# Kernel tuning notes

Hardware: AMD Instinct MI355X
Metric: run time of the kernel (lower is better)

The kernel has to match this reference:

```python
import math
import jax, jax.numpy as jnp
from jax import lax

D_MODEL = 1024
BATCH = 32
SEQ = 256
DEPTH = 4
DEC_BATCH = 8
DEC_SEQ = 2048

GRID_W = 64
N_EVEN = (DEPTH + 1) // 2
N_ODD = DEPTH // 2
N_DIR = 2
N_MOD = 6
D_FF = 4 * D_MODEL
EPS = 1e-6
POS_BASE = 10000.0
D_A = D_MODEL // 2
S5_GROUP = 16
G_A = D_A // S5_GROUP
P_A = 64
D_B = D_MODEL // 2
H_B = 4
DK_B = D_B // H_B
DV_B = D_B // H_B
CHUNK = 64
CONV_K = 4
CONV_LEFT = (CONV_K - 1) // 2
D_RNN = D_MODEL
LRU_BLOCKS = 4
LRU_BS = D_RNN // LRU_BLOCKS
LRU_C = 8.0
IN_EVEN = 2 * D_A + 4 * D_B + 2 * N_DIR * H_B
IN_ODD = 2 * D_RNN


def rms_norm(x, g):
    xf = x.astype(jnp.float32)
    y = xf * lax.rsqrt(jnp.mean(xf * xf, axis=-1, keepdims=True) + EPS)
    return y * g.astype(jnp.float32)


def modulate(h, shift, scale):
    return h * (1.0 + scale) + shift


def split_cols(x, sizes):
    out, start = [], 0
    for s in sizes:
        out.append(x[..., start:start + s])
        start += s
    return out


def l2norm(x):
    return x * lax.rsqrt(jnp.sum(x * x, axis=-1, keepdims=True) + EPS)


def grid_sincos(n_tokens):
    f32 = jnp.float32
    rows = n_tokens // GRID_W
    row = jnp.repeat(jnp.arange(rows, dtype=f32), GRID_W)
    col = jnp.tile(jnp.arange(GRID_W, dtype=f32), rows)
    n_freq = D_MODEL // 4
    omega = POS_BASE ** (-jnp.arange(n_freq, dtype=f32) / n_freq)
    ar = row[:, None] * omega
    ac = col[:, None] * omega
    return jnp.concatenate([jnp.sin(ar), jnp.cos(ar), jnp.sin(ac), jnp.cos(ac)], axis=-1)


def dwconv_centred(x, w, b):
    L = x.shape[1]
    xp = jnp.pad(x, ((0, 0), (CONV_LEFT, CONV_K - 1 - CONV_LEFT), (0, 0)))
    out = b.astype(jnp.float32)
    for j in range(CONV_K):
        out = out + xp[:, j:j + L] * w[j].astype(jnp.float32)
    return out


def _real_combine(l, r):
    a_l, b_l = l
    a_r, b_r = r
    return a_l * a_r, a_r * b_l + b_r


def linear_scan(a, b, h0, reverse):
    a_cum, h = lax.associative_scan(_real_combine, (a, b), axis=1, reverse=reverse)
    h = h + a_cum * h0[:, None]
    final = h[:, 0] if reverse else h[:, -1]
    return h, final


def _complex_combine(l, r):
    ar_l, ai_l, br_l, bi_l = l
    ar_r, ai_r, br_r, bi_r = r
    return (ar_l * ar_r - ai_l * ai_r,
            ar_l * ai_r + ai_l * ar_r,
            ar_r * br_l - ai_r * bi_l + br_r,
            ar_r * bi_l + ai_r * br_l + bi_r)


def complex_scan(a_re, a_im, b_re, b_im, h0_re, h0_im, reverse):
    A_re, A_im, h_re, h_im = lax.associative_scan(
        _complex_combine, (a_re, a_im, b_re, b_im), axis=1, reverse=reverse)
    h0r = h0_re[:, None]
    h0i = h0_im[:, None]
    h_re = h_re + A_re * h0r - A_im * h0i
    h_im = h_im + A_re * h0i + A_im * h0r
    if reverse:
        return h_re, h_im, h_re[:, 0], h_im[:, 0]
    return h_re, h_im, h_re[:, -1], h_im[:, -1]


def s5_mixer(u, z, lam_re, lam_im, log_dt, b_re, b_im, c_re, c_im, d_skip, h0_re, h0_im):
    f32 = jnp.float32
    bsz, L, _ = u.shape
    uf = u.astype(f32)
    ug = uf.reshape(bsz, L, G_A, S5_GROUP)
    bu_re = jnp.einsum('blgc,gpc->blgp', ug, b_re.astype(f32))
    bu_im = jnp.einsum('blgc,gpc->blgp', ug, b_im.astype(f32))
    y = uf * d_skip.astype(f32)
    finals_re, finals_im = [], []
    for d in range(N_DIR):
        lr = lam_re[d].astype(f32)
        li = lam_im[d].astype(f32)
        dt = jnp.exp(log_dt[d].astype(f32))[:, None]
        mag = jnp.exp(lr * dt)
        ar = mag * jnp.cos(li * dt)
        ai = mag * jnp.sin(li * dt)
        den = lr * lr + li * li
        fr = ((ar - 1.0) * lr + ai * li) / den
        fi = (ai * lr - (ar - 1.0) * li) / den
        br = fr * bu_re - fi * bu_im
        bi = fr * bu_im + fi * bu_re
        shape = br.shape
        h_re, h_im, f_re, f_im = complex_scan(
            jnp.broadcast_to(ar, shape), jnp.broadcast_to(ai, shape), br, bi,
            h0_re[:, d].astype(f32), h0_im[:, d].astype(f32), reverse=(d == 1))
        y = y + (jnp.einsum('blgp,gcp->blgc', h_re, c_re.astype(f32))
                 - jnp.einsum('blgp,gcp->blgc', h_im, c_im.astype(f32))).reshape(bsz, L, D_A)
        finals_re.append(f_re)
        finals_im.append(f_im)
    out = jax.nn.gelu(y) * jax.nn.sigmoid(z.astype(f32))
    return out, jnp.stack(finals_re, axis=1), jnp.stack(finals_im, axis=1)


def gated_delta_chunked(q, k, v, beta, g, S0):
    bsz, L, H, _ = q.shape
    dv = v.shape[-1]
    n = L // CHUNK

    def to_chunks(t):
        return t.reshape(bsz, n, CHUNK, H, -1).transpose(1, 0, 3, 2, 4)

    qc, kc, vc = to_chunks(q), to_chunks(k), to_chunks(v)
    bc = beta.reshape(bsz, n, CHUNK, H).transpose(1, 0, 3, 2)
    gc = jnp.cumsum(g.reshape(bsz, n, CHUNK, H).transpose(1, 0, 3, 2), axis=-1)
    idx = jnp.arange(CHUNK)
    incl = idx[:, None] >= idx[None, :]
    strict = idx[:, None] > idx[None, :]
    decay = jnp.exp(jnp.where(incl, gc[..., :, None] - gc[..., None, :], -jnp.inf))
    kb = kc * bc[..., None]
    vb = vc * bc[..., None]
    lmat = jnp.where(strict, jnp.einsum('nbhcd,nbhed->nbhce', kb, kc) * decay, 0.0)
    a_mat = lmat + jnp.eye(CHUNK, dtype=lmat.dtype)
    rhs = jnp.concatenate([vb, kb * jnp.exp(gc)[..., None]], axis=-1)
    sol = lax.linalg.triangular_solve(a_mat, rhs, left_side=True, lower=True, unit_diagonal=True)
    u_c, w_c = sol[..., :dv], sol[..., dv:]
    qk = jnp.where(incl, jnp.einsum('nbhcd,nbhed->nbhce', qc, kc) * decay, 0.0)

    def step(S, xs):
        q_i, k_i, u_i, w_i, g_i, qk_i = xs
        v_new = u_i - jnp.einsum('bhck,bhkv->bhcv', w_i, S)
        o_i = (jnp.einsum('bhck,bhkv->bhcv', q_i * jnp.exp(g_i)[..., None], S)
               + jnp.einsum('bhce,bhev->bhcv', qk_i, v_new))
        g_last = g_i[..., -1:]
        S = (S * jnp.exp(g_last)[..., None]
             + jnp.einsum('bhck,bhcv->bhkv', k_i * jnp.exp(g_last - g_i)[..., None], v_new))
        return S, o_i

    S_fin, o = lax.scan(step, S0, (qc, kc, u_c, w_c, gc, qk))
    o = o.transpose(1, 0, 3, 2, 4).reshape(bsz, L, H, dv)
    return o, S_fin


def gdn_mixer(q, k, v, z, a_raw, b_raw, conv_w, conv_b, a_log, dt_bias, o_norm, S0):
    f32 = jnp.float32
    bsz, L, _ = q.shape
    qkv = jax.nn.silu(dwconv_centred(jnp.concatenate([q, k, v], axis=-1).astype(f32), conv_w, conv_b))
    qh, kh, vh = split_cols(qkv, (D_B, D_B, D_B))
    qh = l2norm(qh.reshape(bsz, L, H_B, DK_B)) * (DK_B ** -0.5)
    kh = l2norm(kh.reshape(bsz, L, H_B, DK_B))
    vh = vh.reshape(bsz, L, H_B, DV_B)
    a_raw = a_raw.astype(f32).reshape(bsz, L, N_DIR, H_B)
    b_raw = b_raw.astype(f32).reshape(bsz, L, N_DIR, H_B)
    o = 0.0
    finals = []
    for d in range(N_DIR):
        beta = jax.nn.sigmoid(b_raw[:, :, d])
        g = -jnp.exp(a_log[d].astype(f32)) * jax.nn.softplus(a_raw[:, :, d] + dt_bias[d].astype(f32))
        s0 = S0[:, d].astype(f32)
        if d == 0:
            o_d, s_d = gated_delta_chunked(qh, kh, vh, beta, g, s0)
        else:
            rev = lambda t: jnp.flip(t, axis=1)
            o_d, s_d = gated_delta_chunked(rev(qh), rev(kh), rev(vh), rev(beta), rev(g), s0)
            o_d = rev(o_d)
        o = o + o_d
        finals.append(s_d)
    o = rms_norm(o, o_norm) * jax.nn.silu(z.astype(f32).reshape(bsz, L, H_B, DV_B))
    return o.reshape(bsz, L, D_B), jnp.stack(finals, axis=1)


def rglru_mixer(xb, yb, conv_w, conv_b, w_r, b_r, w_i, b_i, lam, h0):
    f32 = jnp.float32
    bsz, L, _ = xb.shape
    x = dwconv_centred(xb.astype(f32), conv_w, conv_b)
    xblk = x.reshape(bsz, L, LRU_BLOCKS, LRU_BS)
    h_sum = 0.0
    finals = []
    for d in range(N_DIR):
        r = jax.nn.sigmoid(jnp.einsum('blni,nij->blnj', xblk, w_r[d].astype(f32)).reshape(bsz, L, D_RNN)
                           + b_r[d].astype(f32))
        i = jax.nn.sigmoid(jnp.einsum('blni,nij->blnj', xblk, w_i[d].astype(f32)).reshape(bsz, L, D_RNN)
                           + b_i[d].astype(f32))
        log_a = -LRU_C * r * jax.nn.softplus(-lam[d].astype(f32))
        a = jnp.exp(log_a)
        b = jnp.sqrt(-jnp.expm1(2.0 * log_a)) * (i * x)
        h, h_fin = linear_scan(a, b, h0[:, d].astype(f32), reverse=(d == 1))
        h_sum = h_sum + h
        finals.append(h_fin)
    return h_sum * jax.nn.gelu(yb.astype(f32)), jnp.stack(finals, axis=1)


def trunk(x, mod, s5_re0, s5_im0, delta0, lru0, p):
    dtype = x.dtype
    fin_re, fin_im, fin_delta, fin_lru = [], [], [], []
    for l in range(DEPTH):
        sh_m, sc_m, gt_m, sh_f, sc_f, gt_f = jnp.split(mod[l][:, None, :], N_MOD, axis=-1)
        h = modulate(rms_norm(x, p['norm_mix_pre'][l]), sh_m, sc_m)
        if l % 2 == 0:
            e = l // 2
            u_a, z_a, q, k, v, z_b, a_raw, b_raw = split_cols(
                h @ p['w_in_even'][e], (D_A, D_A, D_B, D_B, D_B, D_B, N_DIR * H_B, N_DIR * H_B))
            y_a, f_re, f_im = s5_mixer(u_a, z_a, p['s5_lam_re'][e], p['s5_lam_im'][e], p['s5_log_dt'][e],
                                       p['s5_b_re'][e], p['s5_b_im'][e], p['s5_c_re'][e], p['s5_c_im'][e],
# ... rest of the reference not shown
```

## Files before the change

kernel.hip:

```cpp
#include <hip/hip_runtime.h>
#include <hip/hip_cooperative_groups.h>
#include <cstdio>
#include <cstdint>
namespace cg = cooperative_groups;
__device__ __forceinline__ int bid_fresh() { int t = blockIdx.x; asm volatile("" : "+s"(t)); return t; }
__device__ __forceinline__ int grid_fresh() { int t = gridDim.x; asm volatile("" : "+s"(t)); return t; }
__device__ __forceinline__ int tid_fresh(int w) { asm volatile("" : "+s"(w)); int l; asm volatile("v_mbcnt_lo_u32_b32 %0, -1, 0\n\tv_mbcnt_hi_u32_b32 %0, -1, %0" : "=v"(l)); return w * 64 + l; }

namespace pg8 {
#define PG8_LAS __attribute__((address_space(3)))
typedef unsigned short bf16_t;
typedef short bf16x8 __attribute__((ext_vector_type(8)));
typedef float f32x4 __attribute__((ext_vector_type(4)));
typedef unsigned u32x4 __attribute__((ext_vector_type(4)));
typedef unsigned u32x2 __attribute__((ext_vector_type(2)));
constexpr int BM = 256, BK = 64, HALF = 128, HTB = HALF * BK * 2, STAGE_BYTES = 8 * HTB, NXCD = 8, WGM = 8;

__host__ __device__ __forceinline__ int lds_byte(int r, int c) { const int st = (r >> 4) * 2 + (c >> 5), rr = r & 15, cc = c & 31, ob = rr * 64 + cc * 2; return st * 1024 + (ob ^ (((ob >> 9) & 1) << 5)); }
__host__ __device__ __forceinline__ void stage_rc(int b, int& R, int& C) { const int st = b / 1024, sb = b % 1024, swz = sb ^ (((sb >> 9) & 1) << 5); R = (st >> 1) * 16 + swz / 64; C = (st & 1) * 32 + (swz % 64) / 2; }
__host__ __device__ __forceinline__ int perm32(int rho) { const int n = rho >> 4, i = rho & 15; return 8 * (i >> 2) + 4 * n + (i & 3); }

struct Unit { int pm, pn; };
struct Gemm { const bf16_t* A; const bf16_t* Bt; int M, N, K, lda, ablk, ashift, ldb, ksplit; };

// ... 70 lines not shown
            PG8_BAR; PG8_WAIT_L(0); PG8_MMA(1, 0, At, B0); PG8_BAR; PG8_SCHED;
            PG8_STAGE(PG8_SB(0, 1), b2 + hstepB, voffB);
            PG8_WAIT_V(6); PG8_BAR; PG8_MMA(1, 1, At, B1); PG8_BAR;
            PG8_LDB(B0, 1, 0); PG8_SCHED; PG8_LDA(At, 1, 0); PG8_STAGE(PG8_SA(0, 1), a2 + hstepA, voffA);
            PG8_WAIT_L(8); PG8_BAR; PG8_WAIT_L(0); PG8_MMA(0, 0, At, B0); PG8_BAR; PG8_SCHED;
            PG8_LDB(B1, 1, 1); PG8_STAGE(PG8_SB(1, 0), b3, voffB);
            PG8_BAR; PG8_WAIT_L(0); PG8_MMA(0, 1, At, B1); PG8_BAR;
            PG8_LDA(At, 1, 1); PG8_STAGE(PG8_SA(1, 0), a3, voffA);
            PG8_BAR; PG8_WAIT_L(0); PG8_MMA(1, 0, At, B0); PG8_BAR; PG8_SCHED;
            PG8_STAGE(PG8_SB(1, 1), b3 + hstepB, voffB);
            PG8_WAIT_V(6); PG8_BAR; PG8_MMA(1, 1, At, B1); PG8_BAR;
        }
        E(acc, cur, wr, wc, fr, fq);
        if (!has_next) break;
#pragma unroll
        for (int a = 0; a < 2; ++a)
#pragma unroll
            for (int b = 0; b < 2; ++b)
#pragma unroll
                for (int m = 0; m < 4; ++m)
#pragma unroll
                    for (int n = 0; n < 2; ++n) acc[a][b][m][n] = (f32x4){0.f, 0.f, 0.f, 0.f};
        cur = nxt; cA = nA; cB = nB; ++ui;
    }
    PG8_WAIT_V(0);
    if (wr == 0) PG8_BAR;
    PG8_BAR;
#undef PG8_ACOL
#undef PG8_BOFF
#undef PG8_SA
#undef PG8_SB
#undef PG8_STAGE
#undef PG8_LDA
#undef PG8_LDB
#undef PG8_MMA
#undef PG8_WAIT_V
#undef PG8_WAIT_L
#undef PG8_BAR
#undef PG8_SCHED
}
}
#define LAS __attribute__((address_space(3)))
typedef unsigned short bf16;
typedef short bf16x8 __attribute__((ext_vector_type(8)));
typedef float f32x4 __attribute__((ext_vector_type(4)));
typedef unsigned u32x4 __attribute__((ext_vector_type(4)));
typedef unsigned u32x2 __attribute__((ext_vector_type(2)));
constexpr int DM = 1024, MT = 24576, MCTX = 8192, LCTX = 256, LLAT = 2048, NWAVES = 8, NTHR = 512;
constexpr int NPROJ_E = 3072, NB_E = 3328, IN_EVEN_LD = 3088;
constexpr float EPSF = 1e-6f;
constexpr size_t MiB = 1u << 20;
constexpr size_t WS_MOD = 0, MOD_BYTES = 4 * 9 * 6144 * 4, WS_S5F = 1 * MiB, WS_AB = 3 * MiB, WS_W1T = 5 * MiB, WS_W2T = 37 * MiB, WS_WINE = 69 * MiB,
                 WS_WOUTE = 82 * MiB, WS_WINO = 86 * MiB, WS_WOUTO = 94 * MiB, WS_WG = 98 * MiB, WS_H = 102 * MiB, WS_BIG = 150 * MiB, WS_YBUF = 294 * MiB,
                 WS_GATES = 246 * MiB, WS_MIX = 342 * MiB, WS_END = 390 * MiB;
constexpr int LDS_BYTES = 147456;
constexpr size_t OUT_S5RE = 25165824, OUT_S5IM = OUT_S5RE + 262144, OUT_DELTA = OUT_S5IM + 262144, OUT_LRU = OUT_DELTA + 8388608;

struct Params { const float* in[40]; float* out; unsigned char* ws; };
enum { I_XP = 0, I_XS, I_S5RE, I_S5IM, I_SDELTA, I_SLRU, I_C, I_CCTX, I_WADA, I_BADA, I_NMIXPRE, I_NMIXPOST, I_NMLPPRE, I_NMLPPOST, I_WMLPIN, I_WMLPOUT, I_WINE, I_WOUTE,
       I_LAMRE, I_LAMIM, I_LOGDT, I_BRE, I_BIM, I_CRE, I_CIM, I_S5D, I_GCONVW, I_GCONVB, I_GALOG, I_GDTB, I_GONORM, I_WINO, I_WOUTO, I_LCONVW, I_LCONVB, I_LWR, I_LBR, I_LWI, I_LBI, I_LLAM };

typedef __bf16 bf2_t __attribute__((ext_vector_type(2)));
typedef float f2_t __attribute__((ext_vector_type(2)));
__device__ __forceinline__ unsigned pk2(float lo, float hi) { const bf2_t v = __builtin_convertvector((f2_t){lo, hi}, bf2_t); return __builtin_bit_cast(unsigned, v); }
__device__ __forceinline__ unsigned f2bf(float f) { return pk2(f, f) & 0xffffu; }
__device__ __forceinline__ float bflo(unsigned w) { return __builtin_bit_cast(float, w << 16); }
__device__ __forceinline__ float bfhi(unsigned w) { return __builtin_bit_cast(float, w & 0xffff0000u); }
__device__ __forceinline__ float bf2f(bf16 b) { return __builtin_bit_cast(float, (unsigned)b << 16); }
__device__ __forceinline__ float sigmoidf_(float x) { return __builtin_amdgcn_rcpf(1.0f + __expf(-x)); }
__device__ __forceinline__ float siluf_(float x) { return x * sigmoidf_(x); }
__device__ __forceinline__ float softplusf_(float x) { return fmaxf(x, 0.f) + __logf(1.0f + __expf(-fabsf(x))); }
__device__ __forceinline__ float geluf_(float x) { const float y = 0.7978845608028654f * (x + 0.044715f * x * x * x); const float t = 1.0f - 2.0f * __builtin_amdgcn_rcpf(__expf(2.0f * y) + 1.0f); return 0.5f * x * (1.0f + t); }
__device__ __forceinline__ float shfl_i(float v, int srclane) { return __builtin_bit_cast(float, __builtin_amdgcn_ds_bpermute(srclane << 2, __builtin_bit_cast(int, v))); }
__device__ __forceinline__ float wave_sum(float v, int lane) {
#pragma unroll
    for (int o = 1; o < 64; o <<= 1) v += shfl_i(v, lane ^ o);
    return v;
}
#define LDS_WAIT() asm volatile("s_waitcnt lgkmcnt(0)" ::: "memory")
#define WAVE_SYNC() do { asm volatile("s_waitcnt lgkmcnt(0)" ::: "memory"); __builtin_amdgcn_wave_barrier(); } while (0)
__device__ __forceinline__ f32x4 mfma16(bf16x8 a, bf16x8 b, f32x4 c) { return __builtin_amdgcn_mfma_f32_16x16x32_bf16(a, b, c, 0, 0, 0); }


#define XB_TMO      128
#define XB_XCNT(j)  (256  + 64 * (j))
#define XB_XSUB(j)  (1280 + 64 * (j))
#define XB_XGEN(j)  (2304 + 64 * (j))
#define XB_TOP      3328
#define XB_TOPGEN   3392
#define XCD_BAR_WORDS 3456
#define XB_SPIN_CAP (1u << 18)
constexpr size_t WS_BAR = 960 * 1024; constexpr int LDS_BARST = LDS_BYTES - 16;
__device__ __forceinline__ unsigned xb_ld(unsigned* p)              { return __hip_atomic_load(p, __ATOMIC_RELAXED, __HIP_MEMORY_SCOPE_AGENT); }
__device__ __forceinline__ unsigned xb_add(unsigned* p, unsigned v) { return __hip_atomic_fetch_add(p, v, __ATOMIC_RELAXED, __HIP_MEMORY_SCOPE_AGENT); }
__device__ __forceinline__ unsigned xb_xcc_id() { return (unsigned)__builtin_amdgcn_s_getreg((3 << 11) | 20) & 0xFu; }
#define XB_SPIN(cond, bar) do { unsigned _sp = 0; while (cond) { __builtin_amdgcn_s_sleep(1); \
    if ((++_sp & 255u) == 0u) { if (xb_ld(&(bar)[XB_TMO])) break; if (_sp > XB_SPIN_CAP) { atomicAdd(&(bar)[XB_TMO], 1u); break; } } } } while (0)
__device__ __forceinline__ void xcd_barrier_complete(unsigned* bar, unsigned x, unsigned& nloc, unsigned& nx) {
    const unsigned G = gridDim.x;
    unsigned sum, cnt, mine, sp = 0u;
    for (;;) {
        sum = 0u; cnt = 0u; mine = 0u;
#pragma unroll
        for (unsigned j = 0; j < 16; ++j) { const unsigned c = xb_ld(&bar[XB_XCNT(j)]); sum += c; cnt += (c > 0u) ? 1u : 0u; mine = (j == x) ? c : mine; }
        if (sum == G) break;
        __builtin_amdgcn_s_sleep(1);
        if ((++sp & 255u) == 0u) { if (xb_ld(&bar[XB_TMO])) break; if (sp > XB_SPIN_CAP) { atomicAdd(&bar[XB_TMO], 1u); break; } }
// ... 99 lines not shown
__device__ __forceinline__ void phase_rownorm(int wid0, const Params& P, int first, const bf16* obuf, const float* modg, int goff, const float* gpost, int has_next, const float* gpre, const float* mods, int soff, bf16* H) {
    const int tid = tid_fresh(wid0), lane = tid & 63, wave = tid >> 6;
    const int gw = bid_fresh() * NWAVES + wave, NGW = grid_fresh() * NWAVES;
    float* X = P.out;
    for (int m = gw; m < MT; m += NGW) {
        const int modrow = m < MCTX ? 0 : 1 + ((m - MCTX) >> 11);
        const float* mr = modg + (size_t)modrow * 6144; const float* ms = mods + (size_t)modrow * 6144;
        f32x4 x[4];
        if (first) {
            if (m < MCTX) {
#pragma unroll
                for (int j = 0; j < 4; ++j) x[j] = *(const f32x4*)(P.in[I_XP] + (size_t)m * DM + lane * 4 + 256 * j);
            } else {
                const int t = (m - MCTX) & 2047; const float prow = (float)(t >> 6), pcol = (float)(t & 63);
                f32x4 om;
#pragma unroll
                for (int e = 0; e < 4; ++e) om[e] = exp2f(-(float)(lane * 4 + e) * (13.287712379549449f / 256.0f));
#pragma unroll
                for (int j = 0; j < 4; ++j) { x[j] = *(const f32x4*)(P.in[I_XS] + (size_t)(m - MCTX) * DM + lane * 4 + 256 * j);
#pragma unroll
                    for (int e = 0; e < 4; ++e) { const float a = (j < 2 ? prow : pcol) * om[e]; x[j][e] += (j & 1) ? cosf(a) : sinf(a); } }
            }
        } else {
            u32x2 ov[4]; float ss = 0.f;
#pragma unroll
            for (int j = 0; j < 4; ++j) { x[j] = *(const f32x4*)(X + (size_t)m * DM + lane * 4 + 256 * j); ov[j] = *(const u32x2*)(obuf + (size_t)m * DM + lane * 4 + 256 * j); }
#pragma unroll
            for (int j = 0; j < 4; ++j) { const float a = bflo(ov[j].x), b = bfhi(ov[j].x), c = bflo(ov[j].y), d = bfhi(ov[j].y); ss += (a * a + b * b) + (c * c + d * d); }
            const float rs = rsqrtf(wave_sum(ss, lane) * (1.0f / DM) + EPSF);
#pragma unroll
            for (int j = 0; j < 4; ++j) { const f32x4 g4 = *(const f32x4*)(gpost + lane * 4 + 256 * j), gt = *(const f32x4*)(mr + goff + lane * 4 + 256 * j);
                f32x4 o4 = (f32x4){bflo(ov[j].x), bfhi(ov[j].x), bflo(ov[j].y), bfhi(ov[j].y)};
                x[j] += gt * (o4 * rs * g4); }
        }
#pragma unroll
        for (int j = 0; j < 4; ++j) *(f32x4*)(X + (size_t)m * DM + lane * 4 + 256 * j) = x[j];
        if (has_next) {
            float ss = 0.f;
#pragma unroll
            for (int j = 0; j < 4; ++j) ss += (x[j][0] * x[j][0] + x[j][1] * x[j][1]) + (x[j][2] * x[j][2] + x[j][3] * x[j][3]);
            const float rs = rsqrtf(wave_sum(ss, lane) * (1.0f / DM) + EPSF);
#pragma unroll
            for (int j = 0; j < 4; ++j) { const f32x4 g4 = *(const f32x4*)(gpre + lane * 4 + 256 * j), sh = *(const f32x4*)(ms + soff + lane * 4 + 256 * j), sc = *(const f32x4*)(ms + soff + 1024 + lane * 4 + 256 * j);
                const f32x4 h4 = (x[j] * rs * g4) * (sc + 1.0f) + sh;
                u32x2 w; w.x = pk2(h4[0], h4[1]); w.y = pk2(h4[2], h4[3]);
                *(u32x2*)(H + (size_t)m * DM + lane * 4 + 256 * j) = w; }
        }
    }
}

using pg8::Unit;
template <int ACT  > struct EpiBf16 {
    bf16* O; int ldc; float* AB;
    __device__ __forceinline__ void operator()(const f32x4 (&acc)[2][2][4][2], const Unit& u, int wr, int wc, int fr, int fq) const {
        const int row0 = u.pm * 256 + wr * 64 + fr, col0 = u.pn * 256 + wc * 32 + 8 * fq;
        if (AB && u.pn * 256 >= ldc) {
            if (wc == 0 && fq < 2) {
#pragma unroll
                for (int ai = 0; ai < 2; ++ai)
#pragma unroll
                    for (int m = 0; m < 4; ++m) { float* p = AB + (size_t)(row0 + ai * 128 + m * 16) * 16 + 8 * fq; *(f32x4*)p = acc[ai][0][m][0]; *(f32x4*)(p + 4) = acc[ai][0][m][1]; }
            }
            return;
        }
#pragma unroll
        for (int ai = 0; ai < 2; ++ai)
#pragma unroll
            for (int m = 0; m < 4; ++m) { bf16* rowp = O + (size_t)(row0 + ai * 128 + m * 16) * ldc + col0;
#pragma unroll
                for (int bj = 0; bj < 2; ++bj) { f32x4 v0 = acc[ai][bj][m][0], v1 = acc[ai][bj][m][1];
                    if (ACT == 1) {
#pragma unroll
                        for (int j = 0; j < 4; ++j) { const float a = fmaxf(v0[j], 0.f), b = fmaxf(v1[j], 0.f); v0[j] = a * a; v1[j] = b * b; } }
                    u32x4 w; w.x = pk2(v0[0], v0[1]); w.y = pk2(v0[2], v0[3]); w.z = pk2(v1[0], v1[1]); w.w = pk2(v1[2], v1[3]);
                    *(u32x4*)(rowp + bj * 128) = w; } }
    }
};
struct EpiSplit {
    bf16* O0; long stride;
    __device__ __forceinline__ void operator()(const f32x4 (&acc)[2][2][4][2], const Unit& u, int wr, int wc, int fr, int fq) const {
        const int row0 = u.pm * 256 + wr * 64 + fr, col0 = (u.pn >> 1) * 256 + wc * 32 + 8 * fq; bf16* O = O0 + (long)(u.pn & 1) * stride;
#pragma unroll
        for (int ai = 0; ai < 2; ++ai)
#pragma unroll
            for (int m = 0; m < 4; ++m) { bf16* rowp = O + (size_t)(row0 + ai * 128 + m * 16) * DM + col0;
#pragma unroll
                for (int bj = 0; bj < 2; ++bj) { const f32x4 v0 = acc[ai][bj][m][0], v1 = acc[ai][bj][m][1];
                    u32x4 w; w.x = pk2(v0[0], v0[1]); w.y = pk2(v0[2], v0[3]); w.z = pk2(v1[0], v1[1]); w.w = pk2(v1[2], v1[3]);
                    *(u32x4*)(rowp + bj * 128) = w; } }
    }
};
struct EpiGates {
    unsigned* G; const bf16* X; const float* br; const float* bi; const float* lam;
    __device__ __forceinline__ void operator()(const f32x4 (&acc)[2][2][4][2], const Unit& u, int wr, int wc, int fr, int fq) const {
        const int row0 = u.pm * 256 + wr * 64 + fr, ch0 = u.pn * 128 + wc * 32 + 8 * fq;
#pragma unroll
        for (int n = 0; n < 2; ++n) {
            const f32x4 vbr = *(const f32x4*)(br + ch0 + 4 * n), vbi = *(const f32x4*)(bi + ch0 + 4 * n), l4 = *(const f32x4*)(lam + ch0 + 4 * n);
            f32x4 vsp;
#pragma unroll
            for (int e = 0; e < 4; ++e) vsp[e] = -8.0f * softplusf_(-l4[e]);
#pragma unroll
            for (int ai = 0; ai < 2; ++ai)
#pragma unroll
                for (int m = 0; m < 4; ++m) { const size_t row = (size_t)(row0 + ai * 128 + m * 16);
                    const u32x2 xv = *(const u32x2*)(X + row * DM + ch0 + 4 * n);
                    const float xs[4] = {bflo(xv.x), bfhi(xv.x), bflo(xv.y), bfhi(xv.y)};
                    u32x4 w;
#pragma unroll
                    for (int e = 0; e < 4; ++e) { const float r = sigmoidf_(acc[ai][0][m][n][e] + vbr[e]), ig = sigmoidf_(acc[ai][1][m][n][e] + vbi[e]);
                        const float la = r * vsp[e]; const float a_ = __expf(la); const float b = __builtin_amdgcn_sqrtf(fmaxf(1.0f - a_ * a_, 0.f)) * ig * xs[e];
                        w[e] = pk2(la * 1.4426950408889634f, b); }
                    *(u32x4*)(G + row * DM + ch0 + 4 * n) = w; }
        }
    }
};
constexpr int S5_WLDS = 12800, BU_P = 132, HS_P = 136;
struct S5Dir { float ar, ai; bf16x8 Bf[8]; };
__device__ __forceinline__ void s5_dir_setup(const Params& P, int e, int d, int g, int lane, float& ar, float& ai, bf16x8 (&Bf)[8], bool needB) {
    const int quad = lane >> 4, l15 = lane & 15;
    const float dt = __expf(P.in[I_LOGDT][(e * 2 + d) * 32 + g]);
    const float lr = P.in[I_LAMRE][((e * 2 + d) * 32 + g) * 64 + lane], li = P.in[I_LAMIM][((e * 2 + d) * 32 + g) * 64 + lane];
    const float mag = expf(lr * dt); ar = mag * cosf(li * dt); ai = mag * sinf(li * dt);
    const float den = lr * lr + li * li;
    const float fr = ((ar - 1.0f) * lr + ai * li) / den, fi = (ai * lr - (ar - 1.0f) * li) / den;
    if (needB) {
#pragma unroll
        for (int nt = 0; nt < 8; ++nt) { const int col = 16 * nt + l15, p = col & 63;
// ... 56 lines not shown
}
__device__ __forceinline__ void s5_task_main(const Params& P, LAS unsigned char* wl, int lane, int e, int sub, int g) {
    const bf16* proj = (const bf16*)(P.ws + WS_BIG); float* ybuf = (float*)(P.ws + WS_YBUF); bf16* mixout = (bf16*)(P.ws + WS_MIX);
    const bool lat = sub >= 32; const int q = sub - 32, b = lat ? (q >> 3) : sub, seg = lat ? (q & 7) : 0;
    const int m0 = lat ? MCTX + b * LLAT + seg * 256 : sub * 256;
    bf16x8 Cf[4]; s5_c_setup(P, e, g, lane, Cf);
    const float dsk = P.in[I_S5D][e * 512 + g * 16 + (lane & 15)];
#pragma unroll 1
    for (int d = 0; d < 2; ++d) {
        float ar, ai; bf16x8 Bf[8]; s5_dir_setup(P, e, d, g, lane, ar, ai, Bf, true);
        float hr = 0.f, hi = 0.f;
        if (lat && ((d == 0 && seg == 0) || (d == 1 && seg == 7))) { const size_t si = ((((size_t)b * 2 + e) * 2 + d) * 32 + g) * 64 + lane; hr = P.in[I_S5RE][si]; hi = P.in[I_S5IM][si]; }
        const int ymode = d == 0 ? 0 : (lat ? 1 : 2);
        s5_scan_seg(P, wl, lane, d, g, m0, ar, ai, Bf, Cf, hr, hi, 0, ymode, proj, ybuf, mixout, dsk);
        if (!lat) { const size_t si = ((((size_t)b * 2 + e) * 2 + d) * 32 + g) * 64 + lane; P.out[OUT_S5RE + si] = hr; P.out[OUT_S5IM + si] = hi; }
        else { float* F = (float*)(P.ws + WS_S5F) + ((((size_t)d * 64 + q) * 32 + g) * 64 + lane) * 2; F[0] = hr; F[1] = hi; }
    }
}
__device__ __forceinline__ void s5_task_corr(const Params& P, LAS unsigned char* wl, int lane, int e, int q, int g) {
    const bf16* proj = (const bf16*)(P.ws + WS_BIG); float* ybuf = (float*)(P.ws + WS_YBUF); bf16* mixout = (bf16*)(P.ws + WS_MIX);
    const int b = q >> 3, seg = q & 7, m0 = MCTX + b * LLAT + seg * 256;
    bf16x8 Cf[4]; s5_c_setup(P, e, g, lane, Cf);
    bf16x8 Bf[8];
#pragma unroll
    for (int i = 0; i < 8; ++i) Bf[i] = (bf16x8){0, 0, 0, 0, 0, 0, 0, 0};
    const float* Fb = (const float*)(P.ws + WS_S5F);
#pragma unroll 1
    for (int d = 0; d < 2; ++d) {
        float ar, ai; s5_dir_setup(P, e, d, g, lane, ar, ai, Bf, false);
        float pr = ar, pi = ai;
#pragma unroll
        for (int i = 0; i < 8; ++i) { const float nr = pr * pr - pi * pi, ni = 2.0f * pr * pi; pr = nr; pi = ni; }
        float hr = 0.f, hi = 0.f;
        const int cnt = d == 0 ? seg : 7 - seg;
        for (int i = 0; i < cnt; ++i) { const int sj = d == 0 ? i : 7 - i; const float* F = Fb + ((((size_t)d * 64 + b * 8 + sj) * 32 + g) * 64 + lane) * 2;
            const float nr = pr * hr - pi * hi + F[0], ni = pr * hi + pi * hr + F[1]; hr = nr; hi = ni; }
        if (cnt > 0) s5_scan_seg(P, wl, lane, d, g, m0, ar, ai, Bf, Cf, hr, hi, 1, 1, proj, ybuf, mixout, 0.f);
    }
    __builtin_amdgcn_wave_barrier();
    for (int i = lane; i < 256 * 16; i += 64) { const size_t m = (size_t)(m0 + (i >> 4)); const int ch = g * 16 + (i & 15);
        const float v = ybuf[m * 512 + ch]; const float z = bf2f(proj[m * NPROJ_E + 512 + ch]);
        mixout[m * DM + ch] = (bf16)f2bf(geluf_(v) * sigmoidf_(z)); }
}

#ifndef REP_A
#define REP_A 1
#endif
#ifndef REP_B
#define REP_B 1
#endif
#ifndef REP_C
#define REP_C 1
#endif
#define LDS_BARRIER() do { asm volatile("s_waitcnt lgkmcnt(0)" ::: "memory"); __builtin_amdgcn_s_barrier(); asm volatile("" ::: "memory"); } while (0)
constexpr int G_Q = 0, G_K = 17408, G_V = 34816, G_KT = 52224, G_LM = 70656, G_QK = 89088, G_ST = 98304, G_SM = 133120;
constexpr int P128 = 136, P64 = 72, LMP = 68;
__device__ __forceinline__ bf16x8 ld_split8(const LAS bf16* p) {
    const u32x2 a = *(const LAS u32x2*)p, b = *(const LAS u32x2*)(p + 16);
    return __builtin_bit_cast(bf16x8, (u32x4){a.x, a.y, b.x, b.y});
}
__device__ __forceinline__ bf16x8 pack_acc2(const f32x4& a, const f32x4& b) { return __builtin_bit_cast(bf16x8, (u32x4){pk2(a[0], a[1]), pk2(a[2], a[3]), pk2(b[0], b[1]), pk2(b[2], b[3])}); }
__device__ __forceinline__ void gdn_chain(int wid0, const Params& P, LAS unsigned char* lds, int e, int s, int hd, int dir) {
    const int tid = tid_fresh(wid0), lane = tid & 63, w = __builtin_amdgcn_readfirstlane(tid >> 6), quad = lane >> 4, l15 = lane & 15;
    const bool lat = s >= 32; const int b = lat ? s - 32 : s; const int L = lat ? LLAT : LCTX; const int m0 = lat ? MCTX + b * LLAT : s * LCTX;
    const bf16* proj = (const bf16*)(P.ws + WS_BIG); const float* AB = (const float*)(P.ws + WS_AB);
    bf16* Odir = (bf16*)(P.ws + WS_H) + (size_t)dir * MT * 512;
    int zv; asm volatile("v_mov_b32 %0, 0" : "=v"(zv));
    lds += zv;
    LAS bf16* Qs = (LAS bf16*)(lds + G_Q); LAS bf16* Ks = (LAS bf16*)(lds + G_K); LAS bf16* Vs = (LAS bf16*)(lds + G_V); LAS bf16* KT = (LAS bf16*)(lds + G_KT);
    LAS float* Lm = (LAS float*)(lds + G_LM); LAS bf16* VNT = (LAS bf16*)(lds + G_LM); LAS bf16* QKs = (LAS bf16*)(lds + G_QK); LAS bf16* ST = (LAS bf16*)(lds + G_ST);
    LAS bf16* TM = (LAS bf16*)(lds + G_ST); LAS bf16* TT = TM + 64 * P64; LAS bf16* LR = TT + 64 * P64;
    LAS float* rq = (LAS float*)(lds + G_SM); LAS float* rk = rq + 64; LAS float* gcs = rq + 128; LAS float* betas = rq + 192; LAS float* egs = rq + 256; LAS float* kes = rq + 320;
    f32x4 Sacc[8];
    const size_t sbase = ((((size_t)b * 2 + e) * 2 + dir) * 4 + hd) * 16384;
#pragma unroll
    for (int mt = 0; mt < 8; ++mt) Sacc[mt] = (f32x4){0.f, 0.f, 0.f, 0.f};
    if (lat) { const float* sp = P.in[I_SDELTA] + sbase + (size_t)(quad * 4) * 128 + 16 * w + l15;
#pragma unroll
        for (int mt = 0; mt < 8; ++mt)
#pragma unroll
            for (int jj = 0; jj < 4; ++jj) Sacc[mt][jj] = sp[(16 * mt + jj) * 128]; }
    for (int i = tid; i < 2 * 64 * P64 / 2; i += NTHR) ((LAS unsigned*)TM)[i] = 0u;
    const float alog_e = __expf(P.in[I_GALOG][(e * 2 + dir) * 4 + hd]), dtb = P.in[I_GDTB][(e * 2 + dir) * 4 + hd];
    const int nchunk = L / 64;
    unsigned xqk[19]; bf16 xv[19]; float ab_a = 0.f, ab_b = 0.f;
#define GDN_LOAD(ci_) do { const int tid_ = tid_fresh(wid0); const int dd_ = tid_ & 127, tq_ = __builtin_amdgcn_readfirstlane(tid_ >> 7); \
        const int c0_ = dir ? L - 64 * ((ci_) + 1) : 64 * (ci_); const int tb_ = c0_ + tq_ * 16; \
        _Pragma("unroll") for (int k = 0; k < 19; ++k) { const int t = tb_ - 1 + k; const bool ok = (t >= 0) && (t < L); const bf16* rowp = proj + (size_t)(m0 + (ok ? t : tb_)) * NPROJ_E + 1024 + hd * 128 + dd_; \
            const unsigned a = rowp[0], bq = rowp[512]; const bf16 c = rowp[1024]; xqk[k] = ok ? (a | (bq << 16)) : 0u; xv[k] = ok ? c : (bf16)0; } \
        if (w == 0) { const int ln_ = tid_ & 63; const size_t m_ = (size_t)(m0 + c0_ + (dir ? 63 - ln_ : ln_)); ab_a = AB[m_ * 16 + dir * 4 + hd]; ab_b = AB[m_ * 16 + 8 + dir * 4 + hd]; } } while (0)
    GDN_LOAD(0);
#pragma unroll 1
    for (int ci = 0; ci < nchunk; ++ci) {
        const int tid = tid_fresh(wid0), lane = tid & 63, quad = lane >> 4, l15 = lane & 15;
        const int c0 = dir ? L - 64 * (ci + 1) : 64 * ci;
        LDS_BARRIER();
#ifndef NO_A
        const float cur_a = ab_a, cur_b = ab_b;
        { const int dd = tid & 127, tq = __builtin_amdgcn_readfirstlane(tid >> 7);
#pragma unroll
          for (int part = 0; part < 3; ++part) { const int ccol = part * 512 + hd * 128 + dd;
              const float* cw = P.in[I_GCONVW] + (size_t)e * 4 * 1536 + ccol; const float w0 = cw[0], w1 = cw[1536], w2 = cw[3072], w3 = cw[4608], cb = P.in[I_GCONVB][e * 1536 + ccol];
              LAS bf16* dst = part == 0 ? Qs : (part == 1 ? Ks : Vs);
#pragma unroll
              for (int n = 0; n < 16; ++n) {
                  float x0, x1, x2, x3;
                  if (part == 0) { x0 = bflo(xqk[n]); x1 = bflo(xqk[n + 1]); x2 = bflo(xqk[n + 2]); x3 = bflo(xqk[n + 3]); }
                  else if (part == 1) { x0 = bfhi(xqk[n]); x1 = bfhi(xqk[n + 1]); x2 = bfhi(xqk[n + 2]); x3 = bfhi(xqk[n + 3]); }
                  else { x0 = bf2f(xv[n]); x1 = bf2f(xv[n + 1]); x2 = bf2f(xv[n + 2]); x3 = bf2f(xv[n + 3]); }
                  const float v = cb + w0 * x0 + w1 * x1 + w2 * x2 + w3 * x3;
                  const int nn = tq * 16 + n; const int r = dir ? 63 - nn : nn;
                  dst[r * P128 + dd] = (bf16)f2bf(siluf_(v)); } } }
        if (ci + 1 < nchunk) GDN_LOAD(ci + 1);
#endif
        LDS_BARRIER();
#pragma unroll 1
        for (int repB = 0; repB < REP_B; ++repB)
        { const int rowid = tid >> 2, part = tid & 3; LAS bf16* src = (rowid < 64 ? Qs : Ks) + (rowid & 63) * P128 + part * 32;
          float ss = 0.f;
#pragma unroll
          for (int i = 0; i < 4; ++i) { const u32x4 v = *(const LAS u32x4*)(src + 8 * i);
#pragma unroll
              for (int j = 0; j < 4; ++j) { const float a = bflo(v[j]), c = bfhi(v[j]); ss += a * a + c * c; } }
          ss += shfl_i(ss, lane ^ 1); ss += shfl_i(ss, lane ^ 2);
          if (part == 0) { if (rowid < 64) rq[rowid] = rsqrtf(ss + EPSF) * 0.08838834764831845f; else rk[rowid - 64] = rsqrtf(ss + EPSF); }
          if (w == 0) { const int t = c0 + (dir ? 63 - lane : lane); const size_t m = (size_t)(m0 + t);
              const float araw = cur_a, braw = cur_b;
              const float gg = -alog_e * softplusf_(araw + dtb);
              float gc = gg;
#pragma unroll
              for (int o = 1; o < 64; o <<= 1) { const float t2 = shfl_i(gc, (lane - o) & 63); if (lane >= o) gc += t2; }
              const float glast = shfl_i(gc, 63);
              gcs[lane] = gc; betas[lane] = sigmoidf_(braw); egs[lane] = __expf(gc); kes[lane] = __expf(glast - gc);
              if (lane == 0) rq[384] = __expf(glast); } }
        LDS_BARRIER();
#ifndef NO_C
#pragma unroll 1
        for (int repC = 0; repC < REP_C; ++repC)
        { const int mt = w & 3; const bool isq = w >= 4; LAS bf16* src = isq ? Qs : Ks;
          bf16x8 a[4];
#pragma unroll
          for (int ks = 0; ks < 4; ++ks) a[ks] = *(const LAS bf16x8*)(src + (16 * mt + l15) * P128 + 32 * ks + quad * 8);
#pragma unroll 1
          for (int nt = 0; nt < 4; ++nt) { f32x4 acc = (f32x4){0.f, 0.f, 0.f, 0.f};
#pragma unroll
              for (int ks = 0; ks < 4; ++ks) { const bf16x8 bb = *(const LAS bf16x8*)(Ks + (16 * nt + l15) * P128 + 32 * ks + quad * 8); acc = mfma16(a[ks], bb, acc); }
              const int j = 16 * nt + l15; const float rkj = rk[j], gcj = gcs[j];
              f32x4 lv;
#pragma unroll
              for (int jj = 0; jj < 4; ++jj) { const int i = 16 * mt + quad * 4 + jj; const float dec = __expf(fminf(gcs[i] - gcj, 0.f));
                  lv[jj] = (i > j) ? acc[jj] * rk[i] * rkj * betas[i] * dec : 0.f;
                  if (isq) QKs[i * P64 + j] = (bf16)f2bf((i >= j) ? acc[jj] * rq[i] * rkj * dec : 0.f); }
              if (!isq) { *(LAS f32x4*)(Lm + j * LMP + 16 * mt + quad * 4) = lv;
#pragma unroll
                  for (int jj = 0; jj < 4; ++jj) LR[(16 * mt + quad * 4 + jj) * P64 + j] = (bf16)f2bf(nt < mt ? lv[jj] : 0.f); } }
          const int dd = tid & 127, tq = tid >> 7;
          unsigned pw[8];
#pragma unroll
          for (int n = 0; n < 16; n += 2) { const int i0 = tq * 16 + n; const float v0 = bf2f(Ks[i0 * P128 + dd]) * rk[i0] * kes[i0], v1 = bf2f(Ks[(i0 + 1) * P128 + dd]) * rk[i0 + 1] * kes[i0 + 1]; pw[n >> 1] = pk2(v0, v1); }
          *(LAS u32x4*)(KT + dd * P64 + tq * 16) = (u32x4){pw[0], pw[1], pw[2], pw[3]};
          *(LAS u32x4*)(KT + dd * P64 + tq * 16 + 8) = (u32x4){pw[4], pw[5], pw[6], pw[7]}; }
#endif
        LDS_BARRIER();
        { const int i = tid >> 3, c0k = (tid & 7) * 16; const float sc = rk[i] * betas[i] * egs[i];
#pragma unroll
// ... 166 lines not shown
                LRU_LD1(gb, pb, yb, t0 + 16);
                LRU_CP1(ga, pa, ya, t0);
                if (t0 + 32 < L) { LRU_LD1(ga, pa, ya, t0 + 32); }
                LRU_CP1(gb, pb, yb, t0 + 16);
            }
        }
        if (!lat) P.out[OUT_LRU + (((size_t)b * 2 + o) * 2 + d) * 1024 + ch] = h;
    }
}
#ifdef PROBE_DUP_GEMM
#define DUPG(x) GSYNC(); x
#else
#define DUPG(x)
#endif
typedef const __attribute__((address_space(4))) Params* KParams;
__device__ __forceinline__ Params load_params(KParams q) { Params r;
#pragma unroll
    for (int i = 0; i < 40; ++i) r.in[i] = q->in[i];
    r.out = q->out; r.ws = q->ws; return r; }
#define FRESH() const int G = grid_fresh(), bid = bid_fresh(); (void)G; (void)bid; KParams pk_ = (KParams)__builtin_amdgcn_kernarg_segment_ptr(); asm volatile("" : "+s"(pk_)); const Params P = load_params(pk_); unsigned char* ws = P.ws; \
    const float* mod = (const float*)(ws + WS_MOD); bf16* H = (bf16*)(ws + WS_H); bf16* BIG = (bf16*)(ws + WS_BIG); bf16* MIX = (bf16*)(ws + WS_MIX); (void)mod; (void)H; (void)BIG; (void)MIX;
#define GSYNC() do { KParams pb_ = (KParams)__builtin_amdgcn_kernarg_segment_ptr(); asm volatile("" : "+s"(pb_)); xcd_barrier(wid0, (unsigned*)(pb_->ws + WS_BAR), lds); } while (0)
__global__ void __launch_bounds__(NTHR, 2) fwd_kernel(Params Parg) {
    extern __shared__ __attribute__((aligned(16))) unsigned char lds_raw[];
    LAS unsigned char* lds = (LAS unsigned char*)lds_raw;
    cg::grid_group grid = cg::this_grid();
    const int wid0 = __builtin_amdgcn_readfirstlane(threadIdx.x >> 6);
    if (threadIdx.x < 4) ((LAS unsigned*)(lds + LDS_BARST))[threadIdx.x] = 0u;
    __syncthreads();
    if (threadIdx.x == 0) (void)xb_add((unsigned*)(Parg.ws + WS_BAR) + XB_XCNT(xb_xcc_id()), 1u);

    { FRESH(); phase_prologue(wid0, P, lds); }
    if (grid_fresh() == 0) grid.sync();
    GSYNC();
#ifdef PROBE_DUP_PRO
    { FRESH(); phase_prologue(wid0, P, lds); }
    GSYNC();
#endif
    { FRESH(); phase_modreduce(wid0, P); }
    GSYNC();
#ifdef PROBE_SYNC
#pragma unroll 1
    for (int i = 0; i < 40; ++i) GSYNC();
#endif
#pragma unroll 1
    for (int l = 0; l < 4; ++l) {
        { FRESH(); const float* modl = mod + (size_t)l * 9 * 6144;
        phase_rownorm(wid0, P, l == 0, MIX, modl - 9 * 6144, 5 * 1024, P.in[I_NMLPPOST] + (l > 0 ? (l - 1) * 1024 : 0), 1, P.in[I_NMIXPRE] + l * 1024, modl, 0, H); }
        GSYNC();
        const int eo = l >> 1;
        {
            FRESH();
            pg8::Gemm g; pg8::StaticOrder S; EpiBf16<0> E;
            if ((l & 1) == 0) { g = pg8::Gemm{H, (const bf16*)(ws + WS_WINE) + (size_t)eo * NB_E * 1024, MT, NB_E, 1024, 1024, 0, 0, 1024, 0}; E = EpiBf16<0>{BIG, NPROJ_E, (float*)(ws + WS_AB)}; }
            else { g = pg8::Gemm{H, (const bf16*)(ws + WS_WINO) + (size_t)eo * 2048 * 1024, MT, 2048, 1024, 1024, 0, 0, 1024, 0}; E = EpiBf16<0>{BIG, 2048, nullptr}; }
            S.init(g.M, g.N, G, bid);
            pg8::gemm_phase(wid0, lds, g, S, E); DUPG(pg8::gemm_phase(wid0, lds, g, S, E);)
        }
        GSYNC();
        if ((l & 1) == 0) {
#ifdef PROBE_DUP_MIX
#pragma unroll 1
            for (int rep = 0; rep < 2; ++rep) { { FRESH(); phase_mix_even(wid0, P, lds, eo, rep == 0 ? 3 : PROBE_DUP_MIX); } GSYNC(); }
#else
            { FRESH(); phase_mix_even(wid0, P, lds, eo); }
            GSYNC();
#endif
            { FRESH(); phase_fin_even(wid0, P, lds, eo); }
            GSYNC();
        } else {
            { FRESH(); phase_conv_odd(wid0, P, eo); }
            GSYNC();
#ifdef PROBE_DUP_CONV
            { FRESH(); phase_conv_odd(wid0, P, eo); }
            GSYNC();
#endif
#pragma unroll 1
            for (int d = 0; d < 2; ++d) {
                { FRESH();
                pg8::Gemm g{H, (const bf16*)(ws + WS_WG) + (size_t)(eo * 2 + d) * 2048 * 256, MT, 2048, 256, 1024, 1, 1, 256, 0};
                EpiGates E{(unsigned*)(ws + WS_GATES), H, P.in[I_LBR] + (eo * 2 + d) * 1024, P.in[I_LBI] + (eo * 2 + d) * 1024, P.in[I_LLAM] + (eo * 2 + d) * 1024};
                pg8::StaticOrder S; S.init(g.M, g.N, G, bid);
                pg8::gemm_phase(wid0, lds, g, S, E); DUPG(pg8::gemm_phase(wid0, lds, g, S, E);) }
                GSYNC();
                { FRESH(); phase_lru_scan(wid0, P, eo, d); }
#ifdef PROBE_DUP_LRU0
                if (d == 0) { GSYNC(); FRESH(); phase_lru_scan(wid0, P, eo, d); }
#endif
                GSYNC();
            }
        }
        {
            FRESH();
            pg8::Gemm g{MIX, (const bf16*)(ws + ((l & 1) ? WS_WOUTO : WS_WOUTE)) + (size_t)eo * 1024 * 1024, MT, 1024, 1024, 1024, 0, 0, 1024, 0};
            EpiBf16<0> E{BIG, 1024, nullptr}; pg8::StaticOrder S; S.init(g.M, g.N, G, bid);
            pg8::gemm_phase(wid0, lds, g, S, E); DUPG(pg8::gemm_phase(wid0, lds, g, S, E);)
        }
        GSYNC();
        { FRESH(); const float* modl = mod + (size_t)l * 9 * 6144;
        phase_rownorm(wid0, P, 0, BIG, modl, 2 * 1024, P.in[I_NMIXPOST] + l * 1024, 1, P.in[I_NMLPPRE] + l * 1024, modl, 3 * 1024, H); }
        GSYNC();
        {
            FRESH();
            pg8::Gemm g{H, (const bf16*)(ws + WS_W1T) + (size_t)l * 4096 * 1024, MT, 4096, 1024, 1024, 0, 0, 1024, 0};
            EpiBf16<1> E{BIG, 4096, nullptr}; pg8::StaticOrder S; S.init(g.M, g.N, G, bid);
            pg8::gemm_phase(wid0, lds, g, S, E); DUPG(pg8::gemm_phase(wid0, lds, g, S, E);)
        }
        GSYNC();
        {
            FRESH();
            pg8::Gemm g{BIG, (const bf16*)(ws + WS_W2T) + (size_t)l * 1024 * 4096, MT, 1024, 4096, 4096, 0, 0, 4096, 0};
            EpiBf16<0> E{MIX, 1024, nullptr}; pg8::StaticOrder S; S.init(g.M, g.N, G, bid);
            pg8::gemm_phase(wid0, lds, g, S, E); DUPG(pg8::gemm_phase(wid0, lds, g, S, E);)
        }
        GSYNC();
    }
    { FRESH();
    phase_rownorm(wid0, P, 0, MIX, mod + (size_t)3 * 9 * 6144, 5 * 1024, P.in[I_NMLPPOST] + 3 * 1024, 0, P.in[I_NMIXPRE], mod, 0, H); }
}

extern "C" void kernel_launch(void* const* d_in, const int* in_sizes, int n_in, void* d_out, int out_size, void* d_ws, size_t ws_size, hipStream_t stream) {
    static int grid = 0;
    if (grid == 0) {
        if (n_in != 40 || ws_size < WS_END) { fprintf(stderr, "kernel_launch: expected 40 inputs and >= %zu bytes of workspace (got %d, %zu)\n", (size_t)WS_END, n_in, ws_size); grid = -1; return; }
        int dev = 0, cus = 0, per_cu = 0;
        if (hipGetDevice(&dev) != hipSuccess || hipDeviceGetAttribute(&cus, hipDeviceAttributeMultiprocessorCount, dev) != hipSuccess) { grid = -1; return; }
        if (hipFuncSetAttribute((const void*)fwd_kernel, hipFuncAttributeMaxDynamicSharedMemorySize, LDS_BYTES) != hipSuccess) { fprintf(stderr, "kernel_launch: hipFuncSetAttribute failed\n"); grid = -1; return; }
        if (hipOccupancyMaxActiveBlocksPerMultiprocessor(&per_cu, (const void*)fwd_kernel, NTHR, LDS_BYTES) != hipSuccess || per_cu < 1) per_cu = 1;
        (void)hipGetLastError();
        grid = cus * per_cu; if (grid > 256) grid = 256;
    }
    if (grid < 0) return;
    (void)hipMemsetAsync((char*)d_ws + WS_BAR, 0, 16384, stream);
    Params p{};
    for (int i = 0; i < 40; ++i) p.in[i] = (const float*)d_in[i];
    p.out = (float*)d_out; p.ws = (unsigned char*)d_ws;
    void* args[] = {&p};
    hipError_t e = hipLaunchCooperativeKernel((const void*)fwd_kernel, dim3(grid), dim3(NTHR), args, LDS_BYTES, stream);
    if (e != hipSuccess) fprintf(stderr, "cooperative launch failed: %s (grid %d)\n", hipGetErrorString(e), grid);
}
```

Before: 5.432 ms.

## Hoist DeltaNet short conv into separate grid phase using GEMM-epilogue halo rows

The width-4 centred short conv on q/k/v moves out of the sequential per-chunk DeltaNet scan into its own grid-wide phase that rewrites the projection buffer in place. Each 64-row chunk's boundary rows are saved to a halo buffer by the input-projection GEMM epilogue, so the in-place conv can still read the neighbour rows it overwrites. The DeltaNet loader then does plain vectorised 16-byte loads into LDS instead of strided scalar loads with conv arithmetic. This takes the conv work off the latency-bound scan path, at the cost of an extra grid sync and an extra read/write pass over the q/k/v columns.

```diff
diff --git a/kernel.hip b/kernel.hip
--- a/kernel.hip
+++ b/kernel.hip
@@ -146,7 +146,7 @@
 constexpr size_t MiB = 1u << 20;
 constexpr size_t WS_MOD = 0, MOD_BYTES = 4 * 9 * 6144 * 4, WS_S5F = 1 * MiB, WS_AB = 3 * MiB, WS_W1T = 5 * MiB, WS_W2T = 37 * MiB, WS_WINE = 69 * MiB,
                  WS_WOUTE = 82 * MiB, WS_WINO = 86 * MiB, WS_WOUTO = 94 * MiB, WS_WG = 98 * MiB, WS_H = 102 * MiB, WS_BIG = 150 * MiB, WS_YBUF = 294 * MiB,
-                 WS_GATES = 246 * MiB, WS_MIX = 342 * MiB, WS_END = 390 * MiB;
+                 WS_GATES = 246 * MiB, WS_MIX = 342 * MiB, WS_HALO = 390 * MiB, WS_END = 390 * MiB + 384 * 3 * 1536 * 2;
 constexpr int LDS_BYTES = 147456;
 constexpr size_t OUT_S5RE = 25165824, OUT_S5IM = OUT_S5RE + 262144, OUT_DELTA = OUT_S5IM + 262144, OUT_LRU = OUT_DELTA + 8388608;
 
@@ -352,6 +352,7 @@
 using pg8::Unit;
 template <int ACT  > struct EpiBf16 {
     bf16* O; int ldc; float* AB;
+    bf16* HALO;
     __device__ __forceinline__ void operator()(const f32x4 (&acc)[2][2][4][2], const Unit& u, int wr, int wc, int fr, int fq) const {
         const int row0 = u.pm * 256 + wr * 64 + fr, col0 = u.pn * 256 + wc * 32 + 8 * fq;
         if (AB && u.pn * 256 >= ldc) {
@@ -373,7 +374,10 @@
 #pragma unroll
                         for (int j = 0; j < 4; ++j) { const float a = fmaxf(v0[j], 0.f), b = fmaxf(v1[j], 0.f); v0[j] = a * a; v1[j] = b * b; } }
                     u32x4 w; w.x = pk2(v0[0], v0[1]); w.y = pk2(v0[2], v0[3]); w.z = pk2(v1[0], v1[1]); w.w = pk2(v1[2], v1[3]);
-                    *(u32x4*)(rowp + bj * 128) = w; } }
+                    *(u32x4*)(rowp + bj * 128) = w;
+                    if (ACT == 0 && HALO && u.pn >= 4 && u.pn < 10 && ((m == 3 && fr == 15) || (m == 0 && fr < 2))) {
+                        const int r = row0 + ai * 128 + m * 16; const int which = (m == 3) ? 0 : 1 + fr;
+                        *(u32x4*)(HALO + ((size_t)(r >> 6) * 3 + which) * 1536 + (col0 + bj * 128 - 1024)) = w; } } }
     }
 };
 struct EpiSplit {
@@ -536,6 +540,27 @@
 #ifndef REP_C
 #define REP_C 1
 #endif
+__device__ __forceinline__ void phase_conv_even(int wid0, const Params& P, int e) {
+    const int tid = tid_fresh(wid0), lane = tid & 63, wave = tid >> 6;
+    const int gw = bid_fresh() * NWAVES + wave, NGW = grid_fresh() * NWAVES;
+    bf16* proj = (bf16*)(P.ws + WS_BIG); const bf16* HALO = (const bf16*)(P.ws + WS_HALO);
+    for (int it = gw; it < 384 * 24; it += NGW) {
+        const int c = it / 24, cgp = it % 24, ccol = cgp * 64 + lane;
+        const int r0 = c * 64;
+        const bool lat = r0 >= MCTX; const int t0 = lat ? ((r0 - MCTX) & 2047) : (r0 & 255); const int L = lat ? LLAT : LCTX;
+        bf16* base = proj + (size_t)r0 * NPROJ_E + 1024 + ccol;
+        bf16 x[67];
+#pragma unroll
+        for (int i = 0; i < 64; ++i) x[i + 1] = base[(size_t)i * NPROJ_E];
+        x[0] = (t0 > 0) ? HALO[((size_t)(c - 1) * 3 + 0) * 1536 + ccol] : (bf16)0;
+        x[65] = (t0 + 64 < L) ? HALO[((size_t)(c + 1) * 3 + 1) * 1536 + ccol] : (bf16)0;
+        x[66] = (t0 + 64 < L) ? HALO[((size_t)(c + 1) * 3 + 2) * 1536 + ccol] : (bf16)0;
+        const float* cw = P.in[I_GCONVW] + (size_t)e * 4 * 1536 + ccol; const float w0 = cw[0], w1 = cw[1536], w2 = cw[3072], w3 = cw[4608], cb = P.in[I_GCONVB][e * 1536 + ccol];
+#pragma unroll
+        for (int i = 0; i < 64; ++i) { const float v = cb + w0 * bf2f(x[i]) + w1 * bf2f(x[i + 1]) + w2 * bf2f(x[i + 2]) + w3 * bf2f(x[i + 3]);
+            base[(size_t)i * NPROJ_E] = (bf16)f2bf(siluf_(v)); }
+    }
+}
 #define LDS_BARRIER() do { asm volatile("s_waitcnt lgkmcnt(0)" ::: "memory"); __builtin_amdgcn_s_barrier(); asm volatile("" ::: "memory"); } while (0)
 constexpr int G_Q = 0, G_K = 17408, G_V = 34816, G_KT = 52224, G_LM = 70656, G_QK = 89088, G_ST = 98304, G_SM = 133120;
 constexpr int P128 = 136, P64 = 72, LMP = 68;
@@ -567,11 +592,10 @@
     for (int i = tid; i < 2 * 64 * P64 / 2; i += NTHR) ((LAS unsigned*)TM)[i] = 0u;
     const float alog_e = __expf(P.in[I_GALOG][(e * 2 + dir) * 4 + hd]), dtb = P.in[I_GDTB][(e * 2 + dir) * 4 + hd];
     const int nchunk = L / 64;
-    unsigned xqk[19]; bf16 xv[19]; float ab_a = 0.f, ab_b = 0.f;
-#define GDN_LOAD(ci_) do { const int tid_ = tid_fresh(wid0); const int dd_ = tid_ & 127, tq_ = __builtin_amdgcn_readfirstlane(tid_ >> 7); \
-        const int c0_ = dir ? L - 64 * ((ci_) + 1) : 64 * (ci_); const int tb_ = c0_ + tq_ * 16; \
-        _Pragma("unroll") for (int k = 0; k < 19; ++k) { const int t = tb_ - 1 + k; const bool ok = (t >= 0) && (t < L); const bf16* rowp = proj + (size_t)(m0 + (ok ? t : tb_)) * NPROJ_E + 1024 + hd * 128 + dd_; \
-            const unsigned a = rowp[0], bq = rowp[512]; const bf16 c = rowp[1024]; xqk[k] = ok ? (a | (bq << 16)) : 0u; xv[k] = ok ? c : (bf16)0; } \
+    u32x4 xr[6]; float ab_a = 0.f, ab_b = 0.f;
+#define GDN_LOAD(ci_) do { const int tid_ = tid_fresh(wid0); const int c0_ = dir ? L - 64 * ((ci_) + 1) : 64 * (ci_); \
+        _Pragma("unroll") for (int k = 0; k < 6; ++k) { const int p_ = tid_ + 512 * k, part_ = p_ >> 10, row_ = (p_ & 1023) >> 4, pc_ = p_ & 15; \
+            xr[k] = *(const u32x4*)(proj + (size_t)(m0 + c0_ + row_) * NPROJ_E + 1024 + part_ * 512 + hd * 128 + pc_ * 8); } \
         if (w == 0) { const int ln_ = tid_ & 63; const size_t m_ = (size_t)(m0 + c0_ + (dir ? 63 - ln_ : ln_)); ab_a = AB[m_ * 16 + dir * 4 + hd]; ab_b = AB[m_ * 16 + 8 + dir * 4 + hd]; } } while (0)
     GDN_LOAD(0);
 #pragma unroll 1
@@ -581,20 +605,10 @@
         LDS_BARRIER();
 #ifndef NO_A
         const float cur_a = ab_a, cur_b = ab_b;
-        { const int dd = tid & 127, tq = __builtin_amdgcn_readfirstlane(tid >> 7);
-#pragma unroll
-          for (int part = 0; part < 3; ++part) { const int ccol = part * 512 + hd * 128 + dd;
-              const float* cw = P.in[I_GCONVW] + (size_t)e * 4 * 1536 + ccol; const float w0 = cw[0], w1 = cw[1536], w2 = cw[3072], w3 = cw[4608], cb = P.in[I_GCONVB][e * 1536 + ccol];
-              LAS bf16* dst = part == 0 ? Qs : (part == 1 ? Ks : Vs);
-#pragma unroll
-              for (int n = 0; n < 16; ++n) {
-                  float x0, x1, x2, x3;
-                  if (part == 0) { x0 = bflo(xqk[n]); x1 = bflo(xqk[n + 1]); x2 = bflo(xqk[n + 2]); x3 = bflo(xqk[n + 3]); }
-                  else if (part == 1) { x0 = bfhi(xqk[n]); x1 = bfhi(xqk[n + 1]); x2 = bfhi(xqk[n + 2]); x3 = bfhi(xqk[n + 3]); }
-                  else { x0 = bf2f(xv[n]); x1 = bf2f(xv[n + 1]); x2 = bf2f(xv[n + 2]); x3 = bf2f(xv[n + 3]); }
-                  const float v = cb + w0 * x0 + w1 * x1 + w2 * x2 + w3 * x3;
-                  const int nn = tq * 16 + n; const int r = dir ? 63 - nn : nn;
-                  dst[r * P128 + dd] = (bf16)f2bf(siluf_(v)); } } }
+#pragma unroll
+        for (int k = 0; k < 6; ++k) { const int p_ = tid + 512 * k, part_ = p_ >> 10, row_ = (p_ & 1023) >> 4, pc_ = p_ & 15;
+            LAS bf16* dst = part_ == 0 ? Qs : (part_ == 1 ? Ks : Vs);
+            *(LAS u32x4*)(dst + (dir ? 63 - row_ : row_) * P128 + pc_ * 8) = xr[k]; }
         if (ci + 1 < nchunk) GDN_LOAD(ci + 1);
 #endif
         LDS_BARRIER();
@@ -867,13 +881,15 @@
         {
             FRESH();
             pg8::Gemm g; pg8::StaticOrder S; EpiBf16<0> E;
-            if ((l & 1) == 0) { g = pg8::Gemm{H, (const bf16*)(ws + WS_WINE) + (size_t)eo * NB_E * 1024, MT, NB_E, 1024, 1024, 0, 0, 1024, 0}; E = EpiBf16<0>{BIG, NPROJ_E, (float*)(ws + WS_AB)}; }
-            else { g = pg8::Gemm{H, (const bf16*)(ws + WS_WINO) + (size_t)eo * 2048 * 1024, MT, 2048, 1024, 1024, 0, 0, 1024, 0}; E = EpiBf16<0>{BIG, 2048, nullptr}; }
+            if ((l & 1) == 0) { g = pg8::Gemm{H, (const bf16*)(ws + WS_WINE) + (size_t)eo * NB_E * 1024, MT, NB_E, 1024, 1024, 0, 0, 1024, 0}; E = EpiBf16<0>{BIG, NPROJ_E, (float*)(ws + WS_AB), (bf16*)(ws + WS_HALO)}; }
+            else { g = pg8::Gemm{H, (const bf16*)(ws + WS_WINO) + (size_t)eo * 2048 * 1024, MT, 2048, 1024, 1024, 0, 0, 1024, 0}; E = EpiBf16<0>{BIG, 2048, nullptr, nullptr}; }
             S.init(g.M, g.N, G, bid);
             pg8::gemm_phase(wid0, lds, g, S, E); DUPG(pg8::gemm_phase(wid0, lds, g, S, E);)
         }
         GSYNC();
         if ((l & 1) == 0) {
+            { FRESH(); phase_conv_even(wid0, P, eo); }
+            GSYNC();
 #ifdef PROBE_DUP_MIX
 #pragma unroll 1
             for (int rep = 0; rep < 2; ++rep) { { FRESH(); phase_mix_even(wid0, P, lds, eo, rep == 0 ? 3 : PROBE_DUP_MIX); } GSYNC(); }
@@ -908,7 +924,7 @@
         {
             FRESH();
             pg8::Gemm g{MIX, (const bf16*)(ws + ((l & 1) ? WS_WOUTO : WS_WOUTE)) + (size_t)eo * 1024 * 1024, MT, 1024, 1024, 1024, 0, 0, 1024, 0};
-            EpiBf16<0> E{BIG, 1024, nullptr}; pg8::StaticOrder S; S.init(g.M, g.N, G, bid);
+            EpiBf16<0> E{BIG, 1024, nullptr, nullptr}; pg8::StaticOrder S; S.init(g.M, g.N, G, bid);
             pg8::gemm_phase(wid0, lds, g, S, E); DUPG(pg8::gemm_phase(wid0, lds, g, S, E);)
         }
         GSYNC();
@@ -918,14 +934,14 @@
         {
             FRESH();
             pg8::Gemm g{H, (const bf16*)(ws + WS_W1T) + (size_t)l * 4096 * 1024, MT, 4096, 1024, 1024, 0, 0, 1024, 0};
-            EpiBf16<1> E{BIG, 4096, nullptr}; pg8::StaticOrder S; S.init(g.M, g.N, G, bid);
+            EpiBf16<1> E{BIG, 4096, nullptr, nullptr}; pg8::StaticOrder S; S.init(g.M, g.N, G, bid);
             pg8::gemm_phase(wid0, lds, g, S, E); DUPG(pg8::gemm_phase(wid0, lds, g, S, E);)
         }
         GSYNC();
         {
             FRESH();
             pg8::Gemm g{BIG, (const bf16*)(ws + WS_W2T) + (size_t)l * 1024 * 4096, MT, 1024, 4096, 4096, 0, 0, 4096, 0};
-            EpiBf16<0> E{MIX, 1024, nullptr}; pg8::StaticOrder S; S.init(g.M, g.N, G, bid);
+            EpiBf16<0> E{MIX, 1024, nullptr, nullptr}; pg8::StaticOrder S; S.init(g.M, g.N, G, bid);
             pg8::gemm_phase(wid0, lds, g, S, E); DUPG(pg8::gemm_phase(wid0, lds, g, S, E);)
         }
         GSYNC();
```

Measured after the change: 5.317 ms. 2.1% less time.
